# Optimization experiments

Measured on AMD Instinct MI355X. Metric: run time of the kernel, lower is better.

## Reference

```python
import math
import jax
import jax.numpy as jnp
from jax import lax
import numpy as np

D_MODEL = 1024
BATCH = 4
SEQ = 4096
DEPTH = 2
DEC_BATCH = 128
DEC_SEQ = 1
PAST_LEN = 8192

GDN_HEADS = 4
GDN_DK = 128
GDN_DV = 128
GDN_CHUNK = 64
CONV_W = 4
LRU_WIDTH = 512
LRU_BLOCKS = 8
LRU_BW = LRU_WIDTH // LRU_BLOCKS
LRU_C = 8.0
SWA_HEADS = 16
SWA_KV_HEADS = 4
SWA_HEAD_DIM = 64
SWA_GROUP = SWA_HEADS // SWA_KV_HEADS
WINDOW = 128
REL_BUCKETS = 32
REL_MAX_DIST = 128
PEER_HEADS = 8
PEER_N_KEYS = 128
PEER_N_EXPERTS = PEER_N_KEYS ** 2
PEER_D_QUERY = 256
PEER_D_SUB = PEER_D_QUERY // 2
PEER_TOPK = 16
PEER_BLOCK = 128
DN_ALPHA = (2 * DEPTH) ** 0.25
DN_BETA = (8 * DEPTH) ** -0.25
LN_EPS = 1e-5
N_AB = (DEPTH + 1) // 2
N_C = DEPTH // 2
GDN_QK_W = GDN_HEADS * GDN_DK
GDN_V_W = GDN_HEADS * GDN_DV
GDN_CONV_CH = 2 * GDN_QK_W + GDN_V_W
AB_IN_COLS = GDN_CONV_CH + GDN_V_W + 2 * GDN_HEADS + 2 * LRU_WIDTH
AB_MIX_W = GDN_V_W + LRU_WIDTH
SWA_Q_W = SWA_HEADS * SWA_HEAD_DIM
SWA_KV_W = SWA_KV_HEADS * SWA_HEAD_DIM
C_IN_COLS = SWA_Q_W + 2 * SWA_KV_W


F32 = jnp.float32


def layer_norm(x, g, b):
    xf = x.astype(F32)
    mu = xf.mean(-1, keepdims=True)
    var = jnp.square(xf - mu).mean(-1, keepdims=True)
    return ((xf - mu) * lax.rsqrt(var + LN_EPS) * g + b).astype(x.dtype)


def causal_conv(x, w, buf, bias=None):
    xp = jnp.concatenate([buf.astype(x.dtype), x], axis=1)
    t_len = x.shape[1]
    y = sum(xp[:, i:i + t_len] * w[i] for i in range(CONV_W))
    if bias is not None:
        y = y + bias
    return y, xp[:, -(CONV_W - 1):]


def l2_normalize(x):
    return x * lax.rsqrt(jnp.sum(x * x, axis=-1, keepdims=True) + 1e-6)


def gated_delta_rule(q, k, v, g, beta, s0):
    bsz, t_len, n_h, _ = q.shape
    n_chunks = -(-t_len // GDN_CHUNK)
    pad = n_chunks * GDN_CHUNK - t_len

    def chunks(t):
        t = jnp.pad(t, [(0, 0), (0, pad)] + [(0, 0)] * (t.ndim - 2))
        t = t.reshape((bsz, n_chunks, GDN_CHUNK) + t.shape[2:])
        return jnp.moveaxis(t, 3, 1)

    q, k, v, g, beta = (chunks(t) for t in (q, k, v, g, beta))
    idx = jnp.arange(GDN_CHUNK)
    incl = idx[:, None] >= idx[None, :]
    strict = idx[:, None] > idx[None, :]
    gc = jnp.cumsum(g, axis=-1)
    decay = jnp.exp(jnp.where(incl, gc[..., :, None] - gc[..., None, :], -jnp.inf))
    kb = k * beta[..., None]
    lower = jnp.where(strict, jnp.einsum('bhncd,bhnsd->bhncs', kb, k) * decay, 0.0)
    rhs = jnp.concatenate([v * beta[..., None], kb * jnp.exp(gc)[..., None]], axis=-1)
    sol = lax.linalg.triangular_solve(lower, rhs, left_side=True, lower=True, unit_diagonal=True)
    u, w = sol[..., :GDN_DV], sol[..., GDN_DV:]
    qk = jnp.einsum('bhncd,bhnsd->bhncs', q, k) * decay

    def step(s, inp):
        q_c, k_c, u_c, w_c, gc_c, qk_c = inp
        v_new = u_c - jnp.einsum('bhcd,bhde->bhce', w_c, s)
        o = (jnp.einsum('bhcd,bhde->bhce', q_c * jnp.exp(gc_c)[..., None], s)
             + jnp.einsum('bhcs,bhse->bhce', qk_c, v_new))
        g_last = gc_c[..., -1:]
        s = (s * jnp.exp(g_last)[..., None]
             + jnp.einsum('bhcd,bhce->bhde', k_c * jnp.exp(g_last - gc_c)[..., None], v_new))
        return s, o

    xs = tuple(jnp.moveaxis(t, 2, 0) for t in (q, k, u, w, gc, qk))
    s_last, o = lax.scan(step, s0, xs)
    o = jnp.moveaxis(o, 0, 2).reshape(bsz, n_h, n_chunks * GDN_CHUNK, GDN_DV)[:, :, :t_len]
    return jnp.moveaxis(o, 1, 2), s_last


def _lru_combine(e1, e2):
    return e1[0] * e2[0], e2[0] * e1[1] + e2[1]


def rg_lru(x, h0, w_r, b_r, w_i, b_i, lam):
    bsz, t_len, _ = x.shape
    xf = x.astype(F32)
    xb = xf.reshape(bsz, t_len, LRU_BLOCKS, LRU_BW)
    r = jax.nn.sigmoid(jnp.einsum('btnc,ncd->btnd', xb, w_r).reshape(bsz, t_len, LRU_WIDTH) + b_r)
    i = jax.nn.sigmoid(jnp.einsum('btnc,ncd->btnd', xb, w_i).reshape(bsz, t_len, LRU_WIDTH) + b_i)
    log_a = -LRU_C * r * jax.nn.softplus(-lam.astype(F32))
    a = jnp.exp(log_a)
    b = jnp.sqrt(-jnp.expm1(2.0 * log_a)) * (i * xf)
    b = b.at[:, 0].add(a[:, 0] * h0.astype(F32))
    _, h = lax.associative_scan(_lru_combine, (a, b), axis=1)
    return h, h[:, -1]


def ab_mixer(x, s0, gdn_buf, h0, lru_buf, w_in, gdn_conv_w, gdn_a_log, gdn_dt_bias, gdn_norm_w,
             lru_conv_w, lru_conv_b, lru_w_r, lru_b_r, lru_w_i, lru_b_i, lru_lam, w_out):
    bsz, t_len, _ = x.shape
    proj = x @ w_in
    splits = np.cumsum([GDN_CONV_CH, GDN_V_W, GDN_HEADS, GDN_HEADS, LRU_WIDTH]).tolist()
    qkv, z, a_raw, b_raw, xr, gate = jnp.split(proj, splits, axis=-1)
    qkv, gdn_buf_new = causal_conv(qkv, gdn_conv_w, gdn_buf)
    qkv = jax.nn.silu(qkv).astype(F32)
    q, k, v = jnp.split(qkv, [GDN_QK_W, 2 * GDN_QK_W], axis=-1)
    q = l2_normalize(q.reshape(bsz, t_len, GDN_HEADS, GDN_DK)) * (GDN_DK ** -0.5)
    k = l2_normalize(k.reshape(bsz, t_len, GDN_HEADS, GDN_DK))
    v = v.reshape(bsz, t_len, GDN_HEADS, GDN_DV)
    beta = jax.nn.sigmoid(b_raw.astype(F32))
    g = -jnp.exp(gdn_a_log.astype(F32)) * jax.nn.softplus(a_raw.astype(F32) + gdn_dt_bias)
    o, s_new = gated_delta_rule(q, k, v, g, beta, s0.astype(F32))
    o = o * lax.rsqrt(jnp.mean(o * o, axis=-1, keepdims=True) + 1e-6) * gdn_norm_w
    o = o * jax.nn.silu(z.astype(F32).reshape(bsz, t_len, GDN_HEADS, GDN_DV))
    o_a = o.reshape(bsz, t_len, GDN_V_W).astype(x.dtype)
    xr, lru_buf_new = causal_conv(xr, lru_conv_w, lru_buf, lru_conv_b)
    h, h_last = rg_lru(xr, h0, lru_w_r, lru_b_r, lru_w_i, lru_b_i, lru_lam)
    o_b = (jax.nn.gelu(gate.astype(F32)) * h).astype(x.dtype)
    y = jnp.concatenate([o_a, o_b], axis=-1) @ w_out
    return y, s_new, gdn_buf_new, h_last, lru_buf_new


def t5_bucket(rel):
    n = jnp.maximum(rel, 0)
    exact = REL_BUCKETS // 2
    nf = jnp.maximum(n, 1).astype(F32)
    large = exact + (jnp.log(nf / exact) / math.log(REL_MAX_DIST / exact)
                     * (REL_BUCKETS - exact)).astype(jnp.int32)
    return jnp.where(n < exact, n, jnp.minimum(large, REL_BUCKETS - 1))


def swa_project(x, w_in, b_in):
    bsz, t_len, _ = x.shape
    proj = x @ w_in + b_in
    q, k, v = jnp.split(proj, [SWA_Q_W, SWA_Q_W + SWA_KV_W], axis=-1)
    return (q.reshape(bsz, t_len, SWA_KV_HEADS, SWA_GROUP, SWA_HEAD_DIM),
            k.reshape(bsz, t_len, SWA_KV_HEADS, SWA_HEAD_DIM),
            v.reshape(bsz, t_len, SWA_KV_HEADS, SWA_HEAD_DIM))


def banded_attention(q, k, v, qpos, kpos, rel_bias, sinks):
    n_blk, n_q = qpos.shape
    n_k = kpos.shape[1]
    rel = qpos[:, :, None] - kpos[:, None, :]
    mask = (rel >= 0) & (rel < WINDOW) & (kpos[:, None, :] >= 0)
    bias = rel_bias.astype(F32)[t5_bucket(rel)]
    bias = bias.reshape(n_blk, n_q, n_k, SWA_KV_HEADS, SWA_GROUP).transpose(0, 3, 4, 1, 2)
    logits = (jnp.einsum('bnqhgd,bnkhd->bnhgqk', q.astype(F32), k.astype(F32)) * (SWA_HEAD_DIM ** -0.5)
              + bias[None])
    logits = jnp.where(mask[None, :, None, None], logits, -jnp.inf)
    sink = sinks.astype(F32).reshape(SWA_KV_HEADS, SWA_GROUP)[None, None, :, :, None, None]
    m = jnp.maximum(logits.max(-1, keepdims=True), sink)
    p = jnp.exp(logits - m)
    probs = p / (p.sum(-1, keepdims=True) + jnp.exp(sink - m))
    return jnp.einsum('bnhgqk,bnkhd->bnqhgd', probs, v.astype(F32))


def swa_prompt(x, w_in, b_in, sinks, w_out, b_out, rel_bias):
    bsz, t_len, _ = x.shape
    q, k, v = swa_project(x, w_in, b_in)
    n_blk = t_len // WINDOW

    def key_blocks(t):
        tp = jnp.concatenate([jnp.zeros_like(t[:, :WINDOW]), t], axis=1)
        prev = tp[:, :t_len].reshape((bsz, n_blk, WINDOW) + t.shape[2:])
        cur = tp[:, WINDOW:].reshape((bsz, n_blk, WINDOW) + t.shape[2:])
        return jnp.concatenate([prev, cur], axis=2)

    base = jnp.arange(n_blk)[:, None] * WINDOW
    qpos = base + jnp.arange(WINDOW)[None, :]
    kpos = base - WINDOW + jnp.arange(2 * WINDOW)[None, :]
    qb = q.reshape(bsz, n_blk, WINDOW, SWA_KV_HEADS, SWA_GROUP, SWA_HEAD_DIM)
    o = banded_attention(qb, key_blocks(k), key_blocks(v), qpos, kpos, rel_bias, sinks)
    y = o.reshape(bsz, t_len, SWA_Q_W).astype(x.dtype) @ w_out + b_out
    return y, k[:, -WINDOW:], v[:, -WINDOW:]


def swa_sample(x, k_buf, v_buf, w_in, b_in, sinks, w_out, b_out, rel_bias):
    bsz, t_len, _ = x.shape
    q, k, v = swa_project(x, w_in, b_in)
    wb = k_buf.shape[1]
    kc = jnp.concatenate([k_buf.astype(k.dtype), k], axis=1)
    vc = jnp.concatenate([v_buf.astype(v.dtype), v], axis=1)
    qpos = (PAST_LEN + jnp.arange(t_len))[None, :]
    kpos = (PAST_LEN - wb + jnp.arange(wb + t_len))[None, :]
    o = banded_attention(q[:, None], kc[:, None], vc[:, None], qpos, kpos, rel_bias, sinks)[:, 0]
    y = o.reshape(bsz, t_len, SWA_Q_W).astype(x.dtype) @ w_out + b_out
    return y, kc[:, -wb:], vc[:, -wb:]


def peer(x, w_q, sub_keys, u_tab, v_tab):
    shp = x.shape
    t = x.reshape(-1, D_MODEL)
    n_tok = t.shape[0]
    n_blocks = -(-n_tok // PEER_BLOCK)
    t = jnp.pad(t, ((0, n_blocks * PEER_BLOCK - n_tok), (0, 0)))
# ... rest of the reference not shown
```

## Files before the change

kernel.hip:

```cpp
#include <hip/hip_runtime.h>
#include <hip/hip_cooperative_groups.h>
#include <cstdio>
#include <cstdint>
namespace cg = cooperative_groups;

namespace pg8 {
#define PG8_LAS __attribute__((address_space(3)))
typedef unsigned short bf16_t;
typedef short bf16x8 __attribute__((ext_vector_type(8)));
typedef float f32x4 __attribute__((ext_vector_type(4)));
typedef unsigned u32x4 __attribute__((ext_vector_type(4)));
constexpr int BM = 256, BK = 64, HALF = 128, HTB = HALF * BK * 2  , STAGE_BYTES = 8 * HTB, NXCD = 8, WGM = 8;

__host__ __device__ __forceinline__ int lds_byte(int r, int c) { const int st = (r >> 4) * 2 + (c >> 5), rr = r & 15, cc = c & 31, ob = rr * 64 + cc * 2; return st * 1024 + (ob ^ (((ob >> 9) & 1) << 5)); }
__host__ __device__ __forceinline__ void stage_rc(int b, int& R, int& C) { const int st = b / 1024, sb = b % 1024, swz = sb ^ (((sb >> 9) & 1) << 5); R = (st >> 1) * 16 + swz / 64; C = (st & 1) * 32 + (swz % 64) / 2; }
__host__ __device__ __forceinline__ int perm32(int rho) { const int n = rho >> 4, i = rho & 15; return 8 * (i >> 2) + 4 * n + (i & 3); }

struct Unit { int pm, pn; };
struct Gemm { const bf16_t* A; const bf16_t* Bt; int M, N, K; };

struct StaticOrder {
    int nM, nN, nwg, G, c;
    __host__ __device__ void init(int M, int N, int G_, int c_) { nM = M / BM; nN = N / BM; nwg = nM * nN; G = G_; c = c_; }
    __host__ __device__ bool next(int i, Unit& u) const {
// ... 193 lines not shown
constexpr float LN_EPS = 1e-5f;
constexpr int NTH = 512, NWAVES = 8;
constexpr int RING_BYTES = 143360, MISC_OFF = RING_BYTES + 320, LDS_BYTES = 147456;

__device__ __forceinline__ float bf2f(bf16 v) { return __uint_as_float((unsigned)v << 16); }
__device__ __forceinline__ float bflo(unsigned w) { return __uint_as_float(w << 16); }
__device__ __forceinline__ float bfhi(unsigned w) { return __uint_as_float(w & 0xffff0000u); }
typedef float f32x2c_t __attribute__((ext_vector_type(2)));
typedef __bf16 bf16x2c_t __attribute__((ext_vector_type(2)));
__device__ __forceinline__ unsigned f2bf(float f) { return (unsigned)__builtin_bit_cast(unsigned short, (__bf16)f); }
__device__ __forceinline__ unsigned pk2(float lo, float hi) { return __builtin_bit_cast(unsigned, __builtin_convertvector((f32x2c_t){lo, hi}, bf16x2c_t)); }
__device__ __forceinline__ float sigmoidf_(float x) { return 1.0f / (1.0f + expf(-x)); }
__device__ __forceinline__ float softplusf_(float x) { return fmaxf(x, 0.f) + log1pf(expf(-fabsf(x))); }
__device__ __forceinline__ float siluf_(float x) { return x / (1.0f + expf(-x)); }
__device__ __forceinline__ float geluf_(float x) { return 0.5f * x * (1.0f + tanhf(0.7978845608028654f * (x + 0.044715f * x * x * x))); }
#define DPPF(v_, ctrl_, rmask_) __int_as_float(__builtin_amdgcn_update_dpp(0, __float_as_int(v_), (ctrl_), (rmask_), 0xf, false))
__device__ __forceinline__ float wave_sum(float v) {
    v += DPPF(v, 0xB1, 0xf); v += DPPF(v, 0x4E, 0xf); v += DPPF(v, 0x141, 0xf); v += DPPF(v, 0x140, 0xf);
    v += DPPF(v, 0x142, 0xa); v += DPPF(v, 0x143, 0xc);
    return __int_as_float(__builtin_amdgcn_readlane(__float_as_int(v), 63));
}
__device__ __forceinline__ float wave_max(float v) {
    v = fmaxf(v, DPPF(v, 0xB1, 0xf)); v = fmaxf(v, DPPF(v, 0x4E, 0xf)); v = fmaxf(v, DPPF(v, 0x141, 0xf)); v = fmaxf(v, DPPF(v, 0x140, 0xf));
    { const float t = __int_as_float(__builtin_amdgcn_update_dpp(__float_as_int(v), __float_as_int(v), 0x142, 0xa, 0xf, false)); v = fmaxf(v, t); }
    { const float t = __int_as_float(__builtin_amdgcn_update_dpp(__float_as_int(v), __float_as_int(v), 0x143, 0xc, 0xf, false)); v = fmaxf(v, t); }
    return __int_as_float(__builtin_amdgcn_readlane(__float_as_int(v), 63));
}

template <bool ABORDER = false>
__device__ __forceinline__ void p0_transpose_item(const float* __restrict__ W, int K, int N, bf16* __restrict__ WT, float* scr, int item, int lane) {
    const int nblk = (N + 31) / 32, kb = item / nblk, nb = item % nblk, k0 = 64 * kb, n0 = 32 * nb;
    const int n_ = n0 + (lane & 31);
    const int ns = ABORDER ? (n_ < 2048 ? n_ : (n_ < ABMAIN ? n_ + 8 : n_ - 1024)) : n_;
#pragma unroll 8
    for (int i = 0; i < 32; ++i) { const int kk = 2 * i + (lane >> 5); scr[kk * 33 + (lane & 31)] = n_ < N ? W[(size_t)(k0 + kk) * N + ns] : 0.f; }
    asm volatile("s_waitcnt lgkmcnt(0)" ::: "memory");
    const int c = lane & 7;
#pragma unroll
    for (int j = 0; j < 4; ++j) { const int n = (lane >> 3) + 8 * j; const float* s = scr + (8 * c) * 33 + n;
        v4u o; o.x = pk2(s[0 * 33], s[1 * 33]); o.y = pk2(s[2 * 33], s[3 * 33]); o.z = pk2(s[4 * 33], s[5 * 33]); o.w = pk2(s[6 * 33], s[7 * 33]);
        *(v4u*)(WT + (size_t)(n0 + n) * K + k0 + 8 * c) = o; }
    asm volatile("s_waitcnt lgkmcnt(0)" ::: "memory");
}
__device__ __forceinline__ void row_to_bf16(const float* __restrict__ xrow, bf16* __restrict__ orow, int lane) {
#pragma unroll
    for (int j = 0; j < 4; ++j) {
        f32x4 v = (f32x4){0.f, 0.f, 0.f, 0.f};
        if (xrow) v = ((const f32x4*)xrow)[lane + 64 * j];
        v2u o; o.x = pk2(v.x, v.y); o.y = pk2(v.z, v.w);
        ((v2u*)orow)[lane + 64 * j] = o;
    }
}

struct AbPrepArgs {
    const bf16* PROJ; const float* st_gdn_conv; const float* st_lru_conv;
    const float* gdn_conv_w; const float* a_log; const float* dt_bias;
    const float* lru_conv_w; const float* lru_conv_b; const float* w_r; const float* b_r; const float* w_i; const float* b_i; const float* lam;
    float* QKV; float* G; float* BETA; float* LA; float* LB;
    float* p_gdn_conv; float* p_lru_conv; float* s_gdn_conv; float* s_lru_conv;
};
__device__ __forceinline__ void ab_prep(const AbPrepArgs& a, int t, float* smem) {
    int tid = threadIdx.x; asm volatile("" : "+v"(tid));
    const int lane = tid & 63, wid = tid >> 6;
    const bool samp = t >= NP; const int sb = t - NP, pos = t % SEQ, b = t / SEQ;
    float* sq = smem;
    float* sx = smem + 1536;
    float* scl = smem + 2048;
    const bf16* prow = a.PROJ + (size_t)t * ABN;
// ... 1417 lines not shown
        unsigned a[16];
#pragma unroll
        for (int s = 0; s < 13; ++s) {
            const int e = s * 4 + q;
            int i, j;
            if (e < 16) { i = 0; j = e; } else if (e < 24) { i = 1; j = e - 16; } else if (e < 29) { i = 2; j = e - 24; } else if (e < 33) { i = 3; j = e - 29; }
            else if (e < 36) { i = 4; j = e - 33; } else if (e < 42) { i = 5 + ((e - 36) >> 1); j = (e - 36) & 1; } else { i = 8 + (e - 42); j = 0; }
            const bool ok = e < 50;
            const float sum = key2f(t0[ok ? i : 0] & ~127u) + key2f(t1[ok ? j : 0] & ~127u);
            a[s] = ok ? ((f2key(sum) & ~255u) | (unsigned)(255 - (i * 16 + j))) : 0u;
        }
        a[13] = 0u; a[14] = 0u; a[15] = 0u;
        bitonic_sort_desc<16>(a);
        merge_top16<1>(a); merge_top16<2>(a);
        float ev[16], sum = 0.f; const float m = key2f(a[0] & ~255u);
#pragma unroll
        for (int j = 0; j < 16; ++j) { ev[j] = __expf(key2f(a[j] & ~255u) - m); sum += ev[j]; }
        const float inv = 1.0f / sum;
        const size_t o = (size_t)(tile * 64 + tk) * 128 + h * 16;
#pragma unroll
        for (int j = 0; j < 16; ++j)
            if ((j >> 2) == q) {
                const int code = 255 - (int)(a[j] & 255u), i = code >> 4, jj = code & 15;
                const int n0 = 127 - (int)(t0[i] & 127u), n1 = 127 - (int)(t1[jj] & 127u);
                EXP[o + j] = n0 * 128 + n1; GATE[o + j] = ev[j] * inv;
            }
    }
    __syncthreads();
}

constexpr int AT_KS = 0, AT_VT = 192 * 72 * 2, AT_BT = AT_VT + 64 * 200 * 2, AT_PW = AT_BT + 4 * 256 * 4, AT_END = AT_PW + 8 * 32 * 72 * 2;
template <int QS>
__device__ __forceinline__ void attn_core(const bf16* __restrict__ PCb, const float* __restrict__ sinks, bf16* __restrict__ ATT, int kvh, int q0, int tb, int wave, int lane, int fr, int fq,
                                          const bf16* Ks, const bf16* Vt, const float* Bt, bf16* Pw, const bf16x8_t (&aQ)[2][2], float sink_raw) {
    constexpr int NT0 = QS ? 2 : 0;
    const int g = wave >> 1, hh = kvh * 4 + g; constexpr int qs = QS;
    f32x4 sc[2][12];
#pragma unroll
    for (int nt = NT0; nt < NT0 + 10; ++nt) {
        const bf16x8_t b0 = *(const bf16x8_t*)(Ks + (nt * 16 + fr) * 72 + 8 * fq), b1 = *(const bf16x8_t*)(Ks + (nt * 16 + fr) * 72 + 32 + 8 * fq);
#pragma unroll
        for (int mt = 0; mt < 2; ++mt) { f32x4 a = (f32x4){0.f, 0.f, 0.f, 0.f}; a = mfma16(aQ[mt][0], b0, a); a = mfma16(aQ[mt][1], b1, a); sc[mt][nt] = a; }
    }
    const float sink = sink_raw * 1.4426950408889634f;
    const float* bt = Bt + g * 256 + 64;
    float rinv[2][4];
    float kadd[12];
#pragma unroll
    for (int nt = NT0; nt < NT0 + 10; ++nt) kadd[nt] = (q0 - 128 + nt * 16 + fr) >= 0 ? 0.f : -INFINITY;
#pragma unroll
    for (int mt = 0; mt < 2; ++mt)
#pragma unroll
        for (int r = 0; r < 4; ++r) {
            const int qi = qs + mt * 16 + 4 * fq + r;
            float mx = sink;
#pragma unroll
            for (int nt = NT0; nt < NT0 + 10; ++nt) {
                const int kk = nt * 16 + fr, rel = qi + 128 - kk;
                const float lg = (sc[mt][nt][r] * (0.125f * 1.4426950408889634f) + bt[rel]) + kadd[nt];
                sc[mt][nt][r] = lg; mx = fmaxf(mx, lg);
            }
            mx = fmaxf(mx, DPPF(mx, 0xB1, 0xf)); mx = fmaxf(mx, DPPF(mx, 0x4E, 0xf)); mx = fmaxf(mx, DPPF(mx, 0x141, 0xf)); mx = fmaxf(mx, DPPF(mx, 0x140, 0xf));
            float sum = 0.f;
#pragma unroll
            for (int nt = NT0; nt < NT0 + 10; ++nt) { const float p = __builtin_amdgcn_exp2f(sc[mt][nt][r] - mx); sc[mt][nt][r] = p; sum += p; }
            sum += DPPF(sum, 0xB1, 0xf); sum += DPPF(sum, 0x4E, 0xf); sum += DPPF(sum, 0x141, 0xf); sum += DPPF(sum, 0x140, 0xf);
            rinv[mt][r] = 1.0f / (sum + __builtin_amdgcn_exp2f(sink - mx));
        }
    f32x4 oacc[2][4];
#pragma unroll
    for (int mt = 0; mt < 2; ++mt)
#pragma unroll
        for (int dt = 0; dt < 4; ++dt) oacc[mt][dt] = (f32x4){0.f, 0.f, 0.f, 0.f};
#pragma unroll
    for (int kc = 0; kc < 3; ++kc) {
#pragma unroll
        for (int mt = 0; mt < 2; ++mt)
#pragma unroll
            for (int n4 = 0; n4 < 4; ++n4)
#pragma unroll
                for (int r = 0; r < 4; ++r) if (kc * 4 + n4 >= NT0 && kc * 4 + n4 < NT0 + 10) Pw[(mt * 16 + 4 * fq + r) * 72 + n4 * 16 + fr] = (bf16)f2bf(sc[mt][kc * 4 + n4][r]);
        asm volatile("s_waitcnt lgkmcnt(0)" ::: "memory");
#pragma unroll
        for (int ks = 0; ks < 2; ++ks) {
            if (kc * 4 + ks * 2 < NT0 || kc * 4 + ks * 2 >= NT0 + 10) continue;
            const bf16x8_t p0 = *(const bf16x8_t*)(Pw + fr * 72 + ks * 32 + 8 * fq), p1 = *(const bf16x8_t*)(Pw + (16 + fr) * 72 + ks * 32 + 8 * fq);
#pragma unroll
            for (int dt = 0; dt < 4; ++dt) {
                const bf16x8_t bv = *(const bf16x8_t*)(Vt + (dt * 16 + fr) * 200 + kc * 64 + ks * 32 + 8 * fq);
                oacc[0][dt] = mfma16(p0, bv, oacc[0][dt]); oacc[1][dt] = mfma16(p1, bv, oacc[1][dt]);
            }
        }
        asm volatile("s_waitcnt lgkmcnt(0)" ::: "memory");
    }
#pragma unroll
    for (int mt = 0; mt < 2; ++mt)
#pragma unroll
        for (int dt = 0; dt < 4; ++dt)
#pragma unroll
            for (int r = 0; r < 4; ++r) Pw[(mt * 16 + 4 * fq + r) * 72 + dt * 16 + fr] = (bf16)f2bf(oacc[mt][dt][r] * rinv[mt][r]);
    asm volatile("s_waitcnt lgkmcnt(0)" ::: "memory");
#pragma unroll
    for (int k = 0; k < 4; ++k) {
        const int ci = lane + 64 * k, row = ci >> 3, part = ci & 7;
        *(v4u*)(ATT + (size_t)(tb + q0 + qs + row) * D + hh * 64 + part * 8) = *(const v4u*)(Pw + row * 72 + part * 8);
    }
}
struct AttnPre { v4u kv[3], vv[3]; float bt[2]; bf16x8_t aQ[2][2]; };
__device__ __forceinline__ void attn_load(AttnPre& p, const bf16* __restrict__ PCb, const float* __restrict__ rel_bias, int un, int tid) {
    const int lane = tid & 63, wave = tid >> 6, fr = lane & 15, fq = lane >> 4;
    const int kvh = un & 3, qblk = (un >> 2) & 63, b = un >> 8, q0 = qblk * 64, tb = b * SEQ;
#pragma unroll
    for (int k = 0; k < 3; ++k) {
        const int ci = tid + 512 * k, row = ci >> 3, part = ci & 7, kpos = q0 - 128 + row;
        p.kv[k] = (v4u){0u, 0u, 0u, 0u}; p.vv[k] = p.kv[k];
        if (kpos >= 0) { const bf16* src = PCb + (size_t)(tb + kpos) * CN + kvh * 64 + part * 8; p.kv[k] = *(const v4u*)(src + 1024); p.vv[k] = *(const v4u*)(src + 1280); }
    }
#pragma unroll
    for (int k = 0; k < 2; ++k) { const int idx = tid + 512 * k, g_ = idx >> 8, rel = (idx & 255) - 64;
        p.bt[k] = (rel >= 0 && rel < 128) ? rel_bias[t5_bucket(rel) * 16 + kvh * 4 + g_] * 1.4426950408889634f : -INFINITY; }
    const int g = wave >> 1, qs = (wave & 1) * 32, hh = kvh * 4 + g;
#pragma unroll
    for (int mt = 0; mt < 2; ++mt)
#pragma unroll
        for (int ks = 0; ks < 2; ++ks) p.aQ[mt][ks] = *(const bf16x8_t*)(PCb + (size_t)(tb + q0 + qs + mt * 16 + fr) * CN + hh * 64 + ks * 32 + 8 * fq);
}
__device__ __forceinline__ void attn_unit(const bf16* __restrict__ PCb, const float* __restrict__ rel_bias, const float* __restrict__ sinks, bf16* __restrict__ ATT, int un, int un_next, AttnPre& pre, unsigned char* lds) {
    int tid = threadIdx.x; asm volatile("" : "+v"(tid));
    const int lane = tid & 63, wave = __builtin_amdgcn_readfirstlane(tid >> 6), fr = lane & 15, fq = lane >> 4;
    const int kvh = un & 3, qblk = (un >> 2) & 63, b = un >> 8;
    const int q0 = qblk * 64, tb = b * SEQ;
    bf16* Ks = (bf16*)(lds + AT_KS); bf16* Vt = (bf16*)(lds + AT_VT); float* Bt = (float*)(lds + AT_BT); bf16* Pw = (bf16*)(lds + AT_PW) + wave * 32 * 72;
#pragma unroll
    for (int k = 0; k < 3; ++k) {
        const int ci = tid + 512 * k, row = ci >> 3, part = ci & 7;
        const v4u kv = pre.kv[k], vv = pre.vv[k];
        *(v4u*)(Ks + row * 72 + part * 8) = kv;
        bf16* vd = Vt + (part * 8) * 200 + row;
        vd[0 * 200] = (bf16)(vv.x & 0xffffu); vd[1 * 200] = (bf16)(vv.x >> 16); vd[2 * 200] = (bf16)(vv.y & 0xffffu); vd[3 * 200] = (bf16)(vv.y >> 16);
        vd[4 * 200] = (bf16)(vv.z & 0xffffu); vd[5 * 200] = (bf16)(vv.z >> 16); vd[6 * 200] = (bf16)(vv.w & 0xffffu); vd[7 * 200] = (bf16)(vv.w >> 16);
    }
    Bt[tid] = pre.bt[0]; Bt[tid + 512] = pre.bt[1];
    bf16x8_t aQ[2][2];
#pragma unroll
    for (int mt = 0; mt < 2; ++mt)
#pragma unroll
        for (int ks = 0; ks < 2; ++ks) aQ[mt][ks] = pre.aQ[mt][ks];
    float sink_raw = sinks[kvh * 4 + (wave >> 1)];
    asm volatile("s_waitcnt vmcnt(0)" : "+v"(sink_raw));
    __syncthreads();
    if (un_next >= 0) attn_load(pre, PCb, rel_bias, un_next, tid);
    if (wave & 1) attn_core<32>(PCb, sinks, ATT, kvh, q0, tb, wave, lane, fr, fq, Ks, Vt, Bt, Pw, aQ, sink_raw);
    else attn_core<0>(PCb, sinks, ATT, kvh, q0, tb, wave, lane, fr, fq, Ks, Vt, Bt, Pw, aQ, sink_raw);
    __syncthreads();
}

__device__ __forceinline__ void swa_attn_sample(const bf16* __restrict__ PCb, const float* __restrict__ cache_k, const float* __restrict__ cache_v,
                                                const float* __restrict__ rel_bias, const float* __restrict__ sinks, bf16* __restrict__ ATT, int gw, int lane) {
    const int sb = gw >> 4, h = gw & 15, kvh = h >> 2, t = NP + sb;
    const bf16* qrow = PCb + (size_t)t * CN + h * 64;
    float lg[2];
#pragma unroll
    for (int rr = 0; rr < 2; ++rr) {
        const int r = lane + 64 * rr;
        float dot = 0.f;
        if (r == 0) {
            const bf16* krow = PCb + (size_t)t * CN + 1024 + kvh * 64;
            for (int d = 0; d < 64; ++d) dot += bf2f(qrow[d]) * bf2f(krow[d]);
        } else {
            const float* krow = cache_k + (((size_t)sb * 128 + (128 - r)) * 4 + kvh) * 64;
#pragma unroll
            for (int d4 = 0; d4 < 16; ++d4) { const float4 kv = *(const float4*)(krow + d4 * 4);
                dot += bf2f(qrow[d4 * 4]) * kv.x + bf2f(qrow[d4 * 4 + 1]) * kv.y + bf2f(qrow[d4 * 4 + 2]) * kv.z + bf2f(qrow[d4 * 4 + 3]) * kv.w; }
        }
        lg[rr] = dot * 0.125f + rel_bias[t5_bucket(r) * 16 + h];
    }
    const float sink = sinks[h];
    const float m = fmaxf(wave_max(fmaxf(lg[0], lg[1])), sink);
    float p[2] = {expf(lg[0] - m), expf(lg[1] - m)};
    const float inv = 1.0f / (wave_sum(p[0] + p[1]) + expf(sink - m));
    float o = 0.f;
#pragma unroll
    for (int rr = 0; rr < 2; ++rr)
#pragma unroll 1
        for (int lb = 0; lb < 64; lb += 16) {
            float vv[16];
// ... 175 lines not shown
    bf16* WINC_T = (bf16*)(ws + WS_WINC); bf16* WOUTC_T = (bf16*)(ws + WS_WOUTC);
    bf16* ABUF = (bf16*)(ws + WS_ABUF);
    bf16* PROJ = (bf16*)(ws + WS_P); float* Y = (float*)(ws + WS_P); bf16* Qb = (bf16*)(ws + WS_P); bf16* PCb = (bf16*)(ws + WS_P); float* Y1 = (float*)(ws + WS_P);
    unsigned char* TAB8 = ws + WS_T; float* TSC = (float*)(ws + WS_T + (size_t)4 * 16384 * D);
    float* R_Q = (float*)(ws + WS_Q + Q_QKVS) - (size_t)NP * 1536; float* X2 = (float*)(ws + WS_A);
    GdnChunkBufs cbuf; cbuf.W = (bf16*)(ws + WS_Q + Q_W); cbuf.QG = (bf16*)(ws + WS_Q + Q_QG); cbuf.KDT = (bf16*)(ws + WS_Q + Q_KDT); cbuf.UT = (bf16*)(ws + WS_Q + Q_UT); cbuf.QK = (bf16*)(ws + WS_Q + Q_QK); cbuf.EGL = (float*)(ws + WS_Q + Q_EGL);
    bf16* Yb = (bf16*)(ws + WS_P);
    float* OUTS = (float*)(ws + WS_Q);
    float* PD = (float*)(ws + WS_P);
    bf16* KEYSB = (bf16*)(ws + WS_KEYS); bf16* WRT = (bf16*)(ws + WS_WGT); bf16* WIT = WRT + 8 * 64 * 64;
    float* HEND = (float*)(ws + WS_HEND); float* PEND = HEND + 4 * 64 * 512; float* CIN = PEND + 4 * 64 * 512;
    float* R_A = (float*)(ws + WS_A); float* R_B = (float*)(ws + WS_B); float* R_O = (float*)(ws + WS_O);
    bf16* ATTB = (bf16*)(ws + WS_X1);
    float* R_G = (float*)(ws + WS_G); float* R_BETA = (float*)(ws + WS_BETA); float* R_GATE = (float*)(ws + WS_GATE); int* R_EXP = (int*)(ws + WS_EXP);

    for (int u = tid; u < (LDS_BYTES - RING_BYTES) / 4; u += NTH) ((unsigned*)(lds + RING_BYTES))[u] = 0u;
    __syncthreads();
    XcdBarrier bar = xcd_barrier_post((unsigned*)(ws + WS_CTL), (volatile LAS unsigned*)((LAS unsigned char*)lds + MISC_OFF) + 8);
#define GRID_BAR() do { xcd_barrier(bar); asm volatile("" : "+v"(tid)); lane = tid & 63; } while (0)
#define PHASE_LOOP(n) for (int vb = b0; vb < (n); vb += nb)
#define PHASE_END __syncthreads()
#define GEMM_PHASE_M(Mrows, EPI, Aptr, Btptr, Nn, ...) do { pg8::Gemm g_{(const pg8::bf16_t*)(Aptr), (const pg8::bf16_t*)(Btptr), (Mrows), (Nn), D}; pg8::StaticOrder S_; S_.init((Mrows), (Nn), nb, b0); \
        pg8::EPI E_{__VA_ARGS__}; pg8::gemm_phase<pg8::EPI, pg8::StaticOrder, true, true>((PG8_LAS unsigned char*)lds, g_, S_, E_); } while (0)
#define GEMM_PHASE(EPI, Aptr, Btptr, Nn, ...) GEMM_PHASE_M(MP, EPI, Aptr, Btptr, Nn, __VA_ARGS__)
#define GEMM_PHASE_SPLIT(Aptr, Btptr, Nn, Optr, biasptr) do { GEMM_PHASE_M(NP, EpiStoreBf16, Aptr, Btptr, Nn, Optr, Nn, biasptr, NP, Nn); \
          \
        for (int j_ = b0 >> 3; (b0 & 7) + 8 * (j_ >> 3) < (Nn) / 64; j_ += nb >> 3) sample_gemm_piece(Aptr, Btptr, biasptr, Optr, Nn, (j_ & 7) | (((b0 & 7) + 8 * (j_ >> 3)) << 3), lds); } while (0)

    {
        float* scr = smem + wave * 4096;
        const int gw = b0 * NWAVES + wave, NGW = nb * NWAVES;
        constexpr int I_AB = 16 * 97, I_OUT = 16 * 32, I_Q = 16 * 64, I_INC = 16 * 48;
        constexpr int NITEMS = I_AB + I_OUT + 2 * I_Q + I_INC + I_OUT;
        for (int it = gw; it < NITEMS; it += NGW) {
            int r = it;
            if (r < I_AB) { p0_transpose_item<true>(w_in_ab, D, ABN, WAB_T, scr, r, lane); continue; } r -= I_AB;
            if (r < I_OUT) { p0_transpose_item(w_out_ab, D, D, WOUT_T, scr, r, lane); continue; } r -= I_OUT;
            if (r < I_Q) { p0_transpose_item(peer_w_q, D, 2048, WQ0_T, scr, r, lane); continue; } r -= I_Q;
            if (r < I_Q) { p0_transpose_item(peer_w_q + (size_t)D * 2048, D, 2048, WQ1_T, scr, r, lane); continue; } r -= I_Q;
            if (r < I_INC) { p0_transpose_item(w_in_c, D, CN, WINC_T, scr, r, lane); continue; } r -= I_INC;
            p0_transpose_item(w_out_c, D, D, WOUTC_T, scr, r, lane);
        }
        for (int it = b0 * NTH + tid; it < 2 * 8 * 64 * 8; it += nb * NTH) {
            const int gsel = it >> 12, nn = (it >> 9) & 7, dd = (it >> 3) & 63, c8 = (it & 7) * 8;
            const float* wsrc = (gsel ? lru_w_i : lru_w_r) + ((size_t)nn * 64 + c8) * 64 + dd;
            v4u o; o.x = pk2(wsrc[0], wsrc[64]); o.y = pk2(wsrc[128], wsrc[192]); o.z = pk2(wsrc[256], wsrc[320]); o.w = pk2(wsrc[384], wsrc[448]);
            *(v4u*)((gsel ? WIT : WRT) + ((size_t)nn * 64 + dd) * 64 + c8) = o;
        }
        for (int m = gw; m < MP + (ABNP - 97 * 32); m += NGW) {
            if (m < MP) row_to_bf16(m < NP ? x_prompt + (size_t)m * D : (m < NT ? x_sample + (size_t)(m - NP) * D : nullptr), ABUF + (size_t)m * D, lane);
            else row_to_bf16(nullptr, WAB_T + (size_t)(97 * 32 + (m - MP)) * D, lane);
        }
    }
    GRID_BAR();
    if (ma.out == nullptr) grid.sync();
    GEMM_PHASE(EpiStoreBf16, ABUF, WAB_T, ABNP, PROJ, ABN, nullptr, NT, ABN);
    GRID_BAR();
    ConvJob cjob; cjob.u0 = peer_u; cjob.v0 = peer_v; cjob.tab = TAB8; cjob.tsc = TSC;
    constexpr int NSPLIT = 32, A_LRU = 4 * NSPLIT, A_GDN = 16 * NSPLIT, B_LRU = 4 * (64 - NSPLIT), B_GDN = 16 * (64 - NSPLIT);
    { AbPrepArgs pa;
      pa.PROJ = PROJ; pa.st_gdn_conv = state_gdn_conv; pa.st_lru_conv = state_lru_conv;
      pa.gdn_conv_w = gdn_conv_w; pa.a_log = gdn_a_log; pa.dt_bias = gdn_dt_bias;
      pa.lru_conv_w = lru_conv_w; pa.lru_conv_b = lru_conv_b; pa.w_r = lru_w_r; pa.b_r = lru_b_r; pa.w_i = lru_w_i; pa.b_i = lru_b_i; pa.lam = lru_lam;
      pa.QKV = R_Q; pa.G = R_G; pa.BETA = R_BETA; pa.LA = R_A; pa.LB = R_B;
      pa.p_gdn_conv = o_p_gdn_conv; pa.p_lru_conv = o_p_lru_conv; pa.s_gdn_conv = o_s_gdn_conv; pa.s_lru_conv = o_s_lru_conv;
      for (int v = b0; v < A_LRU + NS + A_GDN; v += nb) {
          if (v < A_LRU) { lru_prep_unit2(PROJ, lru_conv_w, lru_conv_b, WRT, WIT, lru_b_r, lru_b_i, lru_lam, R_B, R_A, HEND, PEND, o_p_lru_conv, (v / NSPLIT) * 64 + (v % NSPLIT), lds); PHASE_END; }
          else if (v < A_LRU + NS) { ab_prep(pa, NP + (v - A_LRU), smem); PHASE_END; }
          else { const int i = v - A_LRU - NS, h_ = i & 3, n_ = (i >> 2) % NSPLIT, b_ = (i >> 2) / NSPLIT;
                 gdn_prep_unit(PROJ, gdn_conv_w, gdn_a_log, gdn_dt_bias, cbuf, o_p_gdn_conv, (b_ * 64 + n_) * 4 + h_, lds, cjob); }
      } }
    GRID_BAR();
    f32x4 seqS[2]; int seqcur = 0;
    const int seq_p = (b0 & 7) + 8 * (b0 >> 5), seq_s = (b0 >> 3) & 3;
    if (b0 < 64) {
        gdn_seq<0, NSPLIT>(cbuf, R_O, o_p_gdn, seq_p >> 2, seq_p & 3, seq_s, lds, seqS, seqcur);
        table_rows_convert<false>(peer_u + (size_t)16384 * D, TAB8 + (size_t)2 * 16384 * D, TSC + 2 * 16384, 0, 16384, b0 * NWAVES + wave, 64 * NWAVES, lane);
    }
    else for (int v = b0 - 64; v < B_LRU + B_GDN; v += nb - 64) {
        if (v < B_LRU) { lru_prep_unit2(PROJ, lru_conv_w, lru_conv_b, WRT, WIT, lru_b_r, lru_b_i, lru_lam, R_B, R_A, HEND, PEND, o_p_lru_conv, (v / (64 - NSPLIT)) * 64 + NSPLIT + (v % (64 - NSPLIT)), lds); PHASE_END; }
        else { const int i = v - B_LRU, h_ = i & 3, n_ = NSPLIT + (i >> 2) % (64 - NSPLIT), b_ = (i >> 2) / (64 - NSPLIT);
               gdn_prep_unit(PROJ, gdn_conv_w, gdn_a_log, gdn_dt_bias, cbuf, o_p_gdn_conv, (b_ * 64 + n_) * 4 + h_, lds, cjob); }
    }
    GRID_BAR();
    if (b0 < 64) gdn_seq<NSPLIT, 64>(cbuf, R_O, o_p_gdn, seq_p >> 2, seq_p & 3, seq_s, lds, seqS, seqcur);
    else if (b0 < 68) lru_carry(HEND, PEND, CIN, o_p_lru, b0 - 64);
    else {
        for (int v = (b0 - 68) * NWAVES + wave; v < NS * 4 * 8; v += (nb - 68) * NWAVES) gdn_step_sample_w(R_Q, R_G, R_BETA, state_gdn, R_O, o_s_gdn, v, lane);
        for (int v = b0 - 68; v < 128; v += nb - 68) lru_scan(R_A, R_B, state_lru, o_s_lru, NP, 1, NS, v);
        const int gw2 = (b0 - 68) * NWAVES + wave, NGW2 = (nb - 68) * NWAVES;
        for (int m = gw2; m < 512; m += NGW2) row_to_bf16(peer_keys + (size_t)m * D, KEYSB + (size_t)m * D, lane);
        table_rows_convert<true>(peer_v + (size_t)16384 * D, TAB8 + (size_t)3 * 16384 * D, TSC + 3 * 16384, 0, 16384, gw2, NGW2, lane);
    }
    GRID_BAR();
    PHASE_LOOP(NT / 8) { ab_mix_w(PROJ, R_O, R_B, R_A, CIN, gdn_norm_w, ABUF, vb * 8 + wave, lane); }
    GRID_BAR();
    GEMM_PHASE_SPLIT(ABUF, WOUT_T, D, Yb, (const float*)nullptr);
    GRID_BAR();
    PHASE_LOOP(NT / 8) { const int t = vb * 8 + wave;
        ln_res_w<false>(t < NP ? x_prompt + (size_t)t * D : x_sample + (size_t)(t - NP) * D, Yb + (size_t)t * D, ln_mix_g, ln_mix_b, ABUF + (size_t)t * D, lane); }
    GRID_BAR();
    GEMM_PHASE_SPLIT(ABUF, WQ0_T, 2048, Qb, (const float*)nullptr);
    GRID_BAR();
    { bf16x8_t tq_[4]; if (b0 < (NT / 64) * 8) peer_topk_ldq(tq_, Qb, b0 >> 3, b0 & 7, tid);
      if ((nb & 7) == 0) { peer_topk_stage_keys(KEYSB, b0 & 7, lds); PHASE_LOOP((NT / 64) * 8) { peer_topk4(Qb, R_EXP, R_GATE, vb >> 3, vb & 7, lds, tq_, vb + nb < (NT / 64) * 8 ? (vb + nb) >> 3 : -1); } }
      else PHASE_LOOP((NT / 64) * 8) { peer_topk_stage_keys(KEYSB, vb & 7, lds); peer_topk_ldq(tq_, Qb, vb >> 3, vb & 7, tid); peer_topk4(Qb, R_EXP, R_GATE, vb >> 3, vb & 7, lds, tq_, -1); } }
    GRID_BAR();
    asm volatile("" : "+v"(tid)); lane = tid & 63;
    { const int x = b0 & 7, tg0 = b0 >> 3, tgstep = nb >> 3, nit = (NT / 8 - tg0 + tgstep - 1) / tgstep;
      peer_u_loop(ABUF, R_EXP, TAB8 + (size_t)x * 16384 * 128, PD + (size_t)x * NT * 128, x, tg0, tgstep, nit, wave, lane); }
    GRID_BAR();
    PHASE_LOOP(NT / 8) { const int t = vb * 8 + wave; peer_xk(R_EXP + (size_t)t * 128, R_GATE + (size_t)t * 128, PD + (size_t)t * 128, TSC, TSC + 16384, lane); }
    GRID_BAR();
    { const int x = b0 & 7, tg0 = b0 >> 3, tgstep = nb >> 3, nit = (NT / 8 - tg0 + tgstep - 1) / tgstep;
      peer_v_loop(R_EXP, R_GATE, TAB8 + (size_t)16384 * D + (size_t)x * 16384 * 128, OUTS, x, tg0, tgstep, nit, wave, lane); }
    GRID_BAR();
    PHASE_LOOP(NT / 8) { const int t = vb * 8 + wave; peer_xc(ABUF + (size_t)t * D, OUTS + (size_t)t * D, ln_ffn_g, ln_ffn_b, nullptr, ABUF + (size_t)t * D, nullptr, lane); }
    GRID_BAR();

    GEMM_PHASE(EpiStoreBf16, ABUF, WINC_T, CN, PCb, CN, b_in_c, NT, CN);
    GRID_BAR();
    AttnPre apre; attn_load(apre, PCb, rel_bias, b0, tid);
    PHASE_LOOP(1024 + 256 + 260) {
        if (vb < 1024) attn_unit(PCb, rel_bias, swa_sinks, ATTB, vb, vb + nb < 1024 ? vb + nb : -1, apre, lds);
        else if (vb < 1280) swa_attn_sample(PCb, cache_k, cache_v, rel_bias, swa_sinks, ATTB, (vb - 1024) * 8 + wave, lane);
        else swa_kv_out3(PCb, cache_k, cache_v, o_p_k, o_p_v, o_s_k, o_s_v, vb - 1280);
    }
    GRID_BAR();
    GEMM_PHASE_SPLIT(ATTB, WOUTC_T, D, Yb, b_out_c);
    GRID_BAR();
    PHASE_LOOP(NT / 8) { const int t = vb * 8 + wave;
        ln_res_w<true>(ABUF + (size_t)t * D, Yb + (size_t)t * D, ln_mix_g + D, ln_mix_b + D, ABUF + (size_t)t * D, lane); }
    GRID_BAR();
    GEMM_PHASE_SPLIT(ABUF, WQ1_T, 2048, Qb, (const float*)nullptr);
    GRID_BAR();
    { bf16x8_t tq_[4]; if (b0 < (NT / 64) * 8) peer_topk_ldq(tq_, Qb, b0 >> 3, b0 & 7, tid);
      if ((nb & 7) == 0) { peer_topk_stage_keys(KEYSB + (size_t)8 * 2 * 128 * 128, b0 & 7, lds); PHASE_LOOP((NT / 64) * 8) { peer_topk4(Qb, R_EXP, R_GATE, vb >> 3, vb & 7, lds, tq_, vb + nb < (NT / 64) * 8 ? (vb + nb) >> 3 : -1); } }
      else PHASE_LOOP((NT / 64) * 8) { peer_topk_stage_keys(KEYSB + (size_t)8 * 2 * 128 * 128, vb & 7, lds); peer_topk_ldq(tq_, Qb, vb >> 3, vb & 7, tid); peer_topk4(Qb, R_EXP, R_GATE, vb >> 3, vb & 7, lds, tq_, -1); } }
    GRID_BAR();
    asm volatile("" : "+v"(tid)); lane = tid & 63;
    { const int x = b0 & 7, tg0 = b0 >> 3, tgstep = nb >> 3, nit = (NT / 8 - tg0 + tgstep - 1) / tgstep;
      peer_u_loop(ABUF, R_EXP, TAB8 + (size_t)2 * 16384 * D + (size_t)x * 16384 * 128, PD + (size_t)x * NT * 128, x, tg0, tgstep, nit, wave, lane); }
    GRID_BAR();
    PHASE_LOOP(NT / 8) { const int t = vb * 8 + wave; peer_xk(R_EXP + (size_t)t * 128, R_GATE + (size_t)t * 128, PD + (size_t)t * 128, TSC + 2 * 16384, TSC + 3 * 16384, lane); }
    GRID_BAR();
    { const int x = b0 & 7, tg0 = b0 >> 3, tgstep = nb >> 3, nit = (NT / 8 - tg0 + tgstep - 1) / tgstep;
      peer_v_loop(R_EXP, R_GATE, TAB8 + (size_t)3 * 16384 * D + (size_t)x * 16384 * 128, OUTS, x, tg0, tgstep, nit, wave, lane); }
    GRID_BAR();
    PHASE_LOOP(NT / 8) { const int t = vb * 8 + wave; peer_xc(ABUF + (size_t)t * D, OUTS + (size_t)t * D, ln_ffn_g + D, ln_ffn_b + D, o_y + (size_t)t * D, nullptr, nullptr, lane); }
}
}

extern "C" void kernel_launch(void* const* d_in, const int* in_sizes, int n_in,
                              void* d_out, int out_size, void* d_ws, size_t ws_size,
                              hipStream_t stream) {
    static int grid_blocks = 0;
    if (!grid_blocks) {
// ... 20 lines not shown
```

Measured before the change: 1.725 ms.

## Rebalance weight transposes into later phase, batch loads, drop attention prefetch

Several changes at once. The transpose helper now loads all 32 weight values into registers before writing them to LDS, so the global loads can be in flight together. Most weight transposes move out of the first setup loop into a later phase that runs alongside the LRU scan, and the prompt rows are converted to bf16 in batched unrolled loads. The attention unit drops its software prefetch of the next unit's K/V/Q/bias and loads them directly, which lowers register pressure but exposes load latency.

Result: no change. 1.701 ms (-1.3%).

```diff
diff --git a/kernel.hip b/kernel.hip
--- a/kernel.hip
+++ b/kernel.hip
@@ -249,8 +249,11 @@
     const int nblk = (N + 31) / 32, kb = item / nblk, nb = item % nblk, k0 = 64 * kb, n0 = 32 * nb;
     const int n_ = n0 + (lane & 31);
     const int ns = ABORDER ? (n_ < 2048 ? n_ : (n_ < ABMAIN ? n_ + 8 : n_ - 1024)) : n_;
-#pragma unroll 8
-    for (int i = 0; i < 32; ++i) { const int kk = 2 * i + (lane >> 5); scr[kk * 33 + (lane & 31)] = n_ < N ? W[(size_t)(k0 + kk) * N + ns] : 0.f; }
+    float wv_[32];
+#pragma unroll
+    for (int i = 0; i < 32; ++i) { const int kk = 2 * i + (lane >> 5); wv_[i] = n_ < N ? W[(size_t)(k0 + kk) * N + ns] : 0.f; }
+#pragma unroll
+    for (int i = 0; i < 32; ++i) { const int kk = 2 * i + (lane >> 5); scr[kk * 33 + (lane & 31)] = wv_[i]; }
     asm volatile("s_waitcnt lgkmcnt(0)" ::: "memory");
     const int c = lane & 7;
 #pragma unroll
@@ -1734,9 +1737,14 @@
 constexpr int AT_KS = 0, AT_VT = 192 * 72 * 2, AT_BT = AT_VT + 64 * 200 * 2, AT_PW = AT_BT + 4 * 256 * 4, AT_END = AT_PW + 8 * 32 * 72 * 2;
 template <int QS>
 __device__ __forceinline__ void attn_core(const bf16* __restrict__ PCb, const float* __restrict__ sinks, bf16* __restrict__ ATT, int kvh, int q0, int tb, int wave, int lane, int fr, int fq,
-                                          const bf16* Ks, const bf16* Vt, const float* Bt, bf16* Pw, const bf16x8_t (&aQ)[2][2], float sink_raw) {
+                                          const bf16* Ks, const bf16* Vt, const float* Bt, bf16* Pw) {
     constexpr int NT0 = QS ? 2 : 0;
     const int g = wave >> 1, hh = kvh * 4 + g; constexpr int qs = QS;
+    bf16x8_t aQ[2][2];
+#pragma unroll
+    for (int mt = 0; mt < 2; ++mt)
+#pragma unroll
+        for (int ks = 0; ks < 2; ++ks) aQ[mt][ks] = *(const bf16x8_t*)(PCb + (size_t)(tb + q0 + qs + mt * 16 + fr) * CN + hh * 64 + ks * 32 + 8 * fq);
     f32x4 sc[2][12];
 #pragma unroll
     for (int nt = NT0; nt < NT0 + 10; ++nt) {
@@ -1744,7 +1752,7 @@
 #pragma unroll
         for (int mt = 0; mt < 2; ++mt) { f32x4 a = (f32x4){0.f, 0.f, 0.f, 0.f}; a = mfma16(aQ[mt][0], b0, a); a = mfma16(aQ[mt][1], b1, a); sc[mt][nt] = a; }
     }
-    const float sink = sink_raw * 1.4426950408889634f;
+    const float sink = sinks[hh] * 1.4426950408889634f;
     const float* bt = Bt + g * 256 + 64;
     float rinv[2][4];
     float kadd[12];
@@ -1808,26 +1816,7 @@
         *(v4u*)(ATT + (size_t)(tb + q0 + qs + row) * D + hh * 64 + part * 8) = *(const v4u*)(Pw + row * 72 + part * 8);
     }
 }
-struct AttnPre { v4u kv[3], vv[3]; float bt[2]; bf16x8_t aQ[2][2]; };
-__device__ __forceinline__ void attn_load(AttnPre& p, const bf16* __restrict__ PCb, const float* __restrict__ rel_bias, int un, int tid) {
-    const int lane = tid & 63, wave = tid >> 6, fr = lane & 15, fq = lane >> 4;
-    const int kvh = un & 3, qblk = (un >> 2) & 63, b = un >> 8, q0 = qblk * 64, tb = b * SEQ;
-#pragma unroll
-    for (int k = 0; k < 3; ++k) {
-        const int ci = tid + 512 * k, row = ci >> 3, part = ci & 7, kpos = q0 - 128 + row;
-        p.kv[k] = (v4u){0u, 0u, 0u, 0u}; p.vv[k] = p.kv[k];
-        if (kpos >= 0) { const bf16* src = PCb + (size_t)(tb + kpos) * CN + kvh * 64 + part * 8; p.kv[k] = *(const v4u*)(src + 1024); p.vv[k] = *(const v4u*)(src + 1280); }
-    }
-#pragma unroll
-    for (int k = 0; k < 2; ++k) { const int idx = tid + 512 * k, g_ = idx >> 8, rel = (idx & 255) - 64;
-        p.bt[k] = (rel >= 0 && rel < 128) ? rel_bias[t5_bucket(rel) * 16 + kvh * 4 + g_] * 1.4426950408889634f : -INFINITY; }
-    const int g = wave >> 1, qs = (wave & 1) * 32, hh = kvh * 4 + g;
-#pragma unroll
-    for (int mt = 0; mt < 2; ++mt)
-#pragma unroll
-        for (int ks = 0; ks < 2; ++ks) p.aQ[mt][ks] = *(const bf16x8_t*)(PCb + (size_t)(tb + q0 + qs + mt * 16 + fr) * CN + hh * 64 + ks * 32 + 8 * fq);
-}
-__device__ __forceinline__ void attn_unit(const bf16* __restrict__ PCb, const float* __restrict__ rel_bias, const float* __restrict__ sinks, bf16* __restrict__ ATT, int un, int un_next, AttnPre& pre, unsigned char* lds) {
+__device__ __forceinline__ void attn_unit(const bf16* __restrict__ PCb, const float* __restrict__ rel_bias, const float* __restrict__ sinks, bf16* __restrict__ ATT, int un, unsigned char* lds) {
     int tid = threadIdx.x; asm volatile("" : "+v"(tid));
     const int lane = tid & 63, wave = __builtin_amdgcn_readfirstlane(tid >> 6), fr = lane & 15, fq = lane >> 4;
     const int kvh = un & 3, qblk = (un >> 2) & 63, b = un >> 8;
@@ -1835,25 +1824,20 @@
     bf16* Ks = (bf16*)(lds + AT_KS); bf16* Vt = (bf16*)(lds + AT_VT); float* Bt = (float*)(lds + AT_BT); bf16* Pw = (bf16*)(lds + AT_PW) + wave * 32 * 72;
 #pragma unroll
     for (int k = 0; k < 3; ++k) {
-        const int ci = tid + 512 * k, row = ci >> 3, part = ci & 7;
-        const v4u kv = pre.kv[k], vv = pre.vv[k];
+        const int ci = tid + 512 * k, row = ci >> 3, part = ci & 7, kpos = q0 - 128 + row;
+        v4u kv = (v4u){0u, 0u, 0u, 0u}, vv = kv;
+        if (kpos >= 0) { const bf16* src = PCb + (size_t)(tb + kpos) * CN + kvh * 64 + part * 8; kv = *(const v4u*)(src + 1024); vv = *(const v4u*)(src + 1280); }
         *(v4u*)(Ks + row * 72 + part * 8) = kv;
         bf16* vd = Vt + (part * 8) * 200 + row;
         vd[0 * 200] = (bf16)(vv.x & 0xffffu); vd[1 * 200] = (bf16)(vv.x >> 16); vd[2 * 200] = (bf16)(vv.y & 0xffffu); vd[3 * 200] = (bf16)(vv.y >> 16);
         vd[4 * 200] = (bf16)(vv.z & 0xffffu); vd[5 * 200] = (bf16)(vv.z >> 16); vd[6 * 200] = (bf16)(vv.w & 0xffffu); vd[7 * 200] = (bf16)(vv.w >> 16);
     }
-    Bt[tid] = pre.bt[0]; Bt[tid + 512] = pre.bt[1];
-    bf16x8_t aQ[2][2];
-#pragma unroll
-    for (int mt = 0; mt < 2; ++mt)
-#pragma unroll
-        for (int ks = 0; ks < 2; ++ks) aQ[mt][ks] = pre.aQ[mt][ks];
-    float sink_raw = sinks[kvh * 4 + (wave >> 1)];
-    asm volatile("s_waitcnt vmcnt(0)" : "+v"(sink_raw));
-    __syncthreads();
-    if (un_next >= 0) attn_load(pre, PCb, rel_bias, un_next, tid);
-    if (wave & 1) attn_core<32>(PCb, sinks, ATT, kvh, q0, tb, wave, lane, fr, fq, Ks, Vt, Bt, Pw, aQ, sink_raw);
-    else attn_core<0>(PCb, sinks, ATT, kvh, q0, tb, wave, lane, fr, fq, Ks, Vt, Bt, Pw, aQ, sink_raw);
+#pragma unroll
+    for (int k = 0; k < 2; ++k) { const int idx = tid + 512 * k, g_ = idx >> 8, rel = (idx & 255) - 64;
+        Bt[idx] = (rel >= 0 && rel < 128) ? rel_bias[t5_bucket(rel) * 16 + kvh * 4 + g_] * 1.4426950408889634f : -INFINITY; }
+    __syncthreads();
+    if (wave & 1) attn_core<32>(PCb, sinks, ATT, kvh, q0, tb, wave, lane, fr, fq, Ks, Vt, Bt, Pw);
+    else attn_core<0>(PCb, sinks, ATT, kvh, q0, tb, wave, lane, fr, fq, Ks, Vt, Bt, Pw);
     __syncthreads();
 }
 
@@ -2095,22 +2079,25 @@
         const int gw = b0 * NWAVES + wave, NGW = nb * NWAVES;
         constexpr int I_AB = 16 * 97, I_OUT = 16 * 32, I_Q = 16 * 64, I_INC = 16 * 48;
         constexpr int NITEMS = I_AB + I_OUT + 2 * I_Q + I_INC + I_OUT;
-        for (int it = gw; it < NITEMS; it += NGW) {
-            int r = it;
-            if (r < I_AB) { p0_transpose_item<true>(w_in_ab, D, ABN, WAB_T, scr, r, lane); continue; } r -= I_AB;
-            if (r < I_OUT) { p0_transpose_item(w_out_ab, D, D, WOUT_T, scr, r, lane); continue; } r -= I_OUT;
-            if (r < I_Q) { p0_transpose_item(peer_w_q, D, 2048, WQ0_T, scr, r, lane); continue; } r -= I_Q;
-            if (r < I_Q) { p0_transpose_item(peer_w_q + (size_t)D * 2048, D, 2048, WQ1_T, scr, r, lane); continue; } r -= I_Q;
-            if (r < I_INC) { p0_transpose_item(w_in_c, D, CN, WINC_T, scr, r, lane); continue; } r -= I_INC;
-            p0_transpose_item(w_out_c, D, D, WOUTC_T, scr, r, lane);
-        }
+        for (int it = gw; it < I_AB; it += NGW) p0_transpose_item<true>(w_in_ab, D, ABN, WAB_T, scr, it, lane);
         for (int it = b0 * NTH + tid; it < 2 * 8 * 64 * 8; it += nb * NTH) {
             const int gsel = it >> 12, nn = (it >> 9) & 7, dd = (it >> 3) & 63, c8 = (it & 7) * 8;
             const float* wsrc = (gsel ? lru_w_i : lru_w_r) + ((size_t)nn * 64 + c8) * 64 + dd;
             v4u o; o.x = pk2(wsrc[0], wsrc[64]); o.y = pk2(wsrc[128], wsrc[192]); o.z = pk2(wsrc[256], wsrc[320]); o.w = pk2(wsrc[384], wsrc[448]);
             *(v4u*)((gsel ? WIT : WRT) + ((size_t)nn * 64 + dd) * 64 + c8) = o;
         }
-        for (int m = gw; m < MP + (ABNP - 97 * 32); m += NGW) {
+        for (int kb = 0; kb < NP / 2048; kb += 4) {
+            f32x4 v4_[4][4];
+#pragma unroll
+            for (int i = 0; i < 4; ++i)
+#pragma unroll
+                for (int j = 0; j < 4; ++j) v4_[i][j] = ((const f32x4*)(x_prompt + (size_t)(gw + (kb + i) * 2048) * D))[lane + 64 * j];
+#pragma unroll
+            for (int i = 0; i < 4; ++i)
+#pragma unroll
+                for (int j = 0; j < 4; ++j) { v2u o; o.x = pk2(v4_[i][j].x, v4_[i][j].y); o.y = pk2(v4_[i][j].z, v4_[i][j].w); ((v2u*)(ABUF + (size_t)(gw + (kb + i) * 2048) * D))[lane + 64 * j] = o; }
+        }
+        for (int m = NP + gw; m < MP + (ABNP - 97 * 32); m += NGW) {
             if (m < MP) row_to_bf16(m < NP ? x_prompt + (size_t)m * D : (m < NT ? x_sample + (size_t)(m - NP) * D : nullptr), ABUF + (size_t)m * D, lane);
             else row_to_bf16(nullptr, WAB_T + (size_t)(97 * 32 + (m - MP)) * D, lane);
         }
@@ -2153,6 +2140,18 @@
         for (int v = b0 - 68; v < 128; v += nb - 68) lru_scan(R_A, R_B, state_lru, o_s_lru, NP, 1, NS, v);
         const int gw2 = (b0 - 68) * NWAVES + wave, NGW2 = (nb - 68) * NWAVES;
         for (int m = gw2; m < 512; m += NGW2) row_to_bf16(peer_keys + (size_t)m * D, KEYSB + (size_t)m * D, lane);
+        {
+            constexpr int I_OUT = 16 * 32, I_Q = 16 * 64, I_INC = 16 * 48;
+            float* scr = smem + wave * 4096;
+            for (int it = gw2; it < I_OUT + 2 * I_Q + I_INC + I_OUT; it += NGW2) {
+                int r = it;
+                if (r < I_OUT) { p0_transpose_item(w_out_ab, D, D, WOUT_T, scr, r, lane); continue; } r -= I_OUT;
+                if (r < I_Q) { p0_transpose_item(peer_w_q, D, 2048, WQ0_T, scr, r, lane); continue; } r -= I_Q;
+                if (r < I_Q) { p0_transpose_item(peer_w_q + (size_t)D * 2048, D, 2048, WQ1_T, scr, r, lane); continue; } r -= I_Q;
+                if (r < I_INC) { p0_transpose_item(w_in_c, D, CN, WINC_T, scr, r, lane); continue; } r -= I_INC;
+                p0_transpose_item(w_out_c, D, D, WOUTC_T, scr, r, lane);
+            }
+        }
         table_rows_convert<true>(peer_v + (size_t)16384 * D, TAB8 + (size_t)3 * 16384 * D, TSC + 3 * 16384, 0, 16384, gw2, NGW2, lane);
     }
     GRID_BAR();
@@ -2183,9 +2182,8 @@
 
     GEMM_PHASE(EpiStoreBf16, ABUF, WINC_T, CN, PCb, CN, b_in_c, NT, CN);
     GRID_BAR();
-    AttnPre apre; attn_load(apre, PCb, rel_bias, b0, tid);
     PHASE_LOOP(1024 + 256 + 260) {
-        if (vb < 1024) attn_unit(PCb, rel_bias, swa_sinks, ATTB, vb, vb + nb < 1024 ? vb + nb : -1, apre, lds);
+        if (vb < 1024) attn_unit(PCb, rel_bias, swa_sinks, ATTB, vb, lds);
         else if (vb < 1280) swa_attn_sample(PCb, cache_k, cache_v, rel_bias, swa_sinks, ATTB, (vb - 1024) * 8 + wave, lane);
         else swa_kv_out3(PCb, cache_k, cache_v, o_p_k, o_p_v, o_s_k, o_s_v, vb - 1280);
     }
```
